# Kernel optimization log

Measured on AMD Instinct MI355X. Metric: run time of the kernel, lower is better.

## Reference

```python
"""Hybrid autoregressive decoder trunk of DEPTH post-norm (DeepNorm) layers.

Even layers: stick-breaking attention heads and multi-head latent attention (MLA) heads run as
parallel head groups (one combined input projection, outputs concatenated, one output projection).
Odd layers: short gated convolution mixer y = W_out(B * conv3(C * (W_in x))).
Every layer: macaron pair of half-step SwiGLU FFNs, one before and one after the token mixer.
Each sub-layer: x <- LayerNorm(alpha * x + sublayer(x)), alpha = (2*DEPTH)^(1/4).

Input  x: (BATCH, SEQ, D_MODEL) float32
Output  : (BATCH, SEQ, D_MODEL)
"""
import jax, jax.numpy as jnp
from jax import lax

D_MODEL = 1024
BATCH = 4
SEQ = 8192
DEPTH = 4

Q_BLOCK = 128
SB_HEADS = 8
SB_HEAD_DIM = 64
MLA_HEADS = 8
MLA_NOPE_DIM = 64
MLA_ROPE_DIM = 32
MLA_V_DIM = 64
MLA_Q_RANK = 768
MLA_KV_RANK = 256
ROPE_THETA = 10000.0
CONV_WIDTH = D_MODEL
CONV_K = 3
D_FF = 2816
LN_EPS = 1e-5
RMS_EPS = 1e-6
DEEPNORM_ALPHA = (2 * DEPTH) ** 0.25
DEEPNORM_BETA = (8 * DEPTH) ** -0.25
N_EVEN = (DEPTH + 1) // 2
N_ODD = DEPTH // 2
SB_WIDTH = SB_HEADS * SB_HEAD_DIM
MLA_WIDTH = MLA_HEADS * MLA_V_DIM
MIX_IN_SPLITS = (SB_WIDTH, 2 * SB_WIDTH, 3 * SB_WIDTH,
                 3 * SB_WIDTH + MLA_Q_RANK, 3 * SB_WIDTH + MLA_Q_RANK + MLA_KV_RANK)
MIX_IN_WIDTH = 3 * SB_WIDTH + MLA_Q_RANK + MLA_KV_RANK + MLA_ROPE_DIM


def layer_norm(x, g, b):
    xf = x.astype(jnp.float32)
    mu = jnp.mean(xf, -1, keepdims=True)
    var = jnp.mean(jnp.square(xf - mu), -1, keepdims=True)
    y = (xf - mu) * lax.rsqrt(var + LN_EPS) * g.astype(jnp.float32) + b.astype(jnp.float32)
    return y.astype(x.dtype)


def rms_norm(x, g):
    xf = x.astype(jnp.float32)
    y = xf * lax.rsqrt(jnp.mean(xf * xf, -1, keepdims=True) + RMS_EPS) * g.astype(jnp.float32)
    return y.astype(x.dtype)


def swiglu(x, w_gate, w_up, w_down):
    return (jax.nn.silu(x @ w_gate) * (x @ w_up)) @ w_down


def rope_tables(seq, dtype):
    inv_freq = ROPE_THETA ** (-jnp.arange(0, MLA_ROPE_DIM, 2, dtype=jnp.float32) / MLA_ROPE_DIM)
    ang = jnp.arange(seq, dtype=jnp.float32)[:, None] * inv_freq[None, :]
    return jnp.cos(ang).astype(dtype), jnp.sin(ang).astype(dtype)


def apply_rope(x, cos, sin):
    half = x.shape[-1] // 2
    x1, x2 = x[..., :half], x[..., half:]
    return jnp.concatenate([x1 * cos - x2 * sin, x2 * cos + x1 * sin], axis=-1)


def to_blocks(t):
    b, s = t.shape[:2]
    return t.reshape(b, s // Q_BLOCK, Q_BLOCK, *t.shape[2:]).swapaxes(0, 1)


def from_blocks(t):
    nb, b, qb = t.shape[:3]
    return t.swapaxes(0, 1).reshape(b, nb * qb, *t.shape[3:])


def stick_breaking_attention(q, k, v):
    """q, k, v: (B, S, H, d). Strictly causal stick-breaking attention, no positional encoding.
    A[t,s] = beta[t,s] * prod_{s<j<t} (1 - beta[t,j]), beta = sigmoid(q_t.k_s / sqrt(d))."""
    seq, d = q.shape[1], q.shape[-1]
    scale = d ** -0.5
    key_pos = jnp.arange(seq)

    def one_block(args):
        qb, blk = args
        q_pos = blk * Q_BLOCK + jnp.arange(Q_BLOCK)
        z = jnp.einsum('bqhd,bkhd->bhqk', qb, k, preferred_element_type=jnp.float32) * scale
        past = key_pos[None, :] < q_pos[:, None]
        log_beta = jax.nn.log_sigmoid(z)
        log_not = jnp.where(past, log_beta - z, 0.0)
        later = lax.cumsum(log_not, axis=3, reverse=True) - log_not
        w = jnp.where(past, jnp.exp(log_beta + later), 0.0)
        return jnp.einsum('bhqk,bkhd->bqhd', w.astype(v.dtype), v)

    out = lax.map(one_block, (to_blocks(q), jnp.arange(seq // Q_BLOCK)))
    return from_blocks(out)


def mla_attention(q_nope, q_rope, k_nope, k_rope, v):
    """q_nope, k_nope: (B,S,H,dn); q_rope: (B,S,H,dr); k_rope: (B,S,dr) shared by all heads;
    v: (B,S,H,dv). Causal softmax attention (self included)."""
    seq = q_nope.shape[1]
    scale = (MLA_NOPE_DIM + MLA_ROPE_DIM) ** -0.5
    key_pos = jnp.arange(seq)

    def one_block(args):
        qn, qr, blk = args
        q_pos = blk * Q_BLOCK + jnp.arange(Q_BLOCK)
        s = (jnp.einsum('bqhd,bkhd->bhqk', qn, k_nope, preferred_element_type=jnp.float32)
             + jnp.einsum('bqhr,bkr->bhqk', qr, k_rope, preferred_element_type=jnp.float32)) * scale
        s = jnp.where(key_pos[None, :] <= q_pos[:, None], s, -jnp.inf)
        p = jax.nn.softmax(s, axis=-1)
        return jnp.einsum('bhqk,bkhd->bqhd', p.astype(v.dtype), v)

    out = lax.map(one_block, (to_blocks(q_nope), to_blocks(q_rope), jnp.arange(seq // Q_BLOCK)))
    return from_blocks(out)


def attention_group_mixer(x, w_in, q_norm_g, w_uq, kv_norm_g, w_ukv, w_out, cos, sin):
    """Parallel head groups: stick-breaking (8 heads) | MLA (8 heads). x: (B,S,D)."""
    b, s, _ = x.shape
    q_sb, k_sb, v_sb, c_q, c_kv, k_rope = jnp.split(x @ w_in, MIX_IN_SPLITS, axis=-1)
    sb_shape = (b, s, SB_HEADS, SB_HEAD_DIM)
    out_sb = stick_breaking_attention(q_sb.reshape(sb_shape), k_sb.reshape(sb_shape),
                                      v_sb.reshape(sb_shape)).reshape(b, s, SB_WIDTH)
    q = (rms_norm(c_q, q_norm_g) @ w_uq).reshape(b, s, MLA_HEADS, MLA_NOPE_DIM + MLA_ROPE_DIM)
    q_nope = q[..., :MLA_NOPE_DIM]
    q_rope = apply_rope(q[..., MLA_NOPE_DIM:], cos[:, None, :], sin[:, None, :])
    kv = (rms_norm(c_kv, kv_norm_g) @ w_ukv).reshape(b, s, MLA_HEADS, MLA_NOPE_DIM + MLA_V_DIM)
    k_nope, v = kv[..., :MLA_NOPE_DIM], kv[..., MLA_NOPE_DIM:]
    k_rope = apply_rope(k_rope, cos, sin)
    out_mla = mla_attention(q_nope, q_rope, k_nope, k_rope, v).reshape(b, s, MLA_WIDTH)
    return jnp.concatenate([out_sb, out_mla], axis=-1) @ w_out


def short_conv_mixer(x, w_in, conv_w, w_out):
    """y = W_out(B * conv3(C * h)), [B, C, h] = x W_in; causal depthwise width-3 conv."""
    gate_b, gate_c, h = jnp.split(x @ w_in, 3, axis=-1)
    u = gate_c * h
    conv = lax.conv_general_dilated(
        u, conv_w[:, None, :], window_strides=(1,), padding=[(CONV_K - 1, 0)],
        dimension_numbers=('NWC', 'WIO', 'NWC'), feature_group_count=CONV_WIDTH)
    return (gate_b * conv) @ w_out


def _dense(key, shape, fan_in, scale=1.0):
    return jax.random.normal(key, shape, jnp.float32) * (scale * fan_in ** -0.5)


def setup_inputs(seed: int = 0) -> dict:
    key = jax.random.key(seed)
    ks = jax.random.split(key, 16)
    n = lambda k, shape: jax.random.normal(k, shape, jnp.float32)
    mix_out_in = SB_WIDTH + MLA_WIDTH
    return {
        "x": n(ks[0], (BATCH, SEQ, D_MODEL)),
        "ln_g": 1.0 + 0.02 * n(ks[1], (DEPTH, 3, D_MODEL)),
        "ln_b": 0.02 * n(ks[2], (DEPTH, 3, D_MODEL)),
        "ffn_w_gate": _dense(ks[3], (DEPTH, 2, D_MODEL, D_FF), D_MODEL),
        "ffn_w_up": _dense(ks[4], (DEPTH, 2, D_MODEL, D_FF), D_MODEL),
        "ffn_w_down": _dense(ks[5], (DEPTH, 2, D_FF, D_MODEL), D_FF, DEEPNORM_BETA),
        "mix_w_in": _dense(ks[6], (N_EVEN, D_MODEL, MIX_IN_WIDTH), D_MODEL),
        "mla_q_norm_g": 1.0 + 0.02 * n(ks[7], (N_EVEN, MLA_Q_RANK)),
        "mla_w_uq": _dense(ks[8], (N_EVEN, MLA_Q_RANK, MLA_HEADS * (MLA_NOPE_DIM + MLA_ROPE_DIM)), MLA_Q_RANK),
        "mla_kv_norm_g": 1.0 + 0.02 * n(ks[9], (N_EVEN, MLA_KV_RANK)),
        "mla_w_ukv": _dense(ks[10], (N_EVEN, MLA_KV_RANK, MLA_HEADS * (MLA_NOPE_DIM + MLA_V_DIM)), MLA_KV_RANK),
        "mix_w_out": _dense(ks[11], (N_EVEN, mix_out_in, D_MODEL), mix_out_in, DEEPNORM_BETA),
        "conv_w_in": _dense(ks[12], (N_ODD, D_MODEL, 3 * CONV_WIDTH), D_MODEL),
        "conv_w": _dense(ks[13], (N_ODD, CONV_K, CONV_WIDTH), CONV_K),
        "conv_w_out": _dense(ks[14], (N_ODD, CONV_WIDTH, D_MODEL), CONV_WIDTH, DEEPNORM_BETA),
    }


def reference(x, ln_g, ln_b, ffn_w_gate, ffn_w_up, ffn_w_down, mix_w_in, mla_q_norm_g, mla_w_uq,
              mla_kv_norm_g, mla_w_ukv, mix_w_out, conv_w_in, conv_w, conv_w_out):
    cos, sin = rope_tables(x.shape[1], x.dtype)
    for layer in range(DEPTH):
        j = layer // 2
        f1 = swiglu(x, ffn_w_gate[layer, 0], ffn_w_up[layer, 0], ffn_w_down[layer, 0])
        x = layer_norm(DEEPNORM_ALPHA * x + 0.5 * f1, ln_g[layer, 0], ln_b[layer, 0])
        if layer % 2 == 0:
            m = attention_group_mixer(x, mix_w_in[j], mla_q_norm_g[j], mla_w_uq[j], mla_kv_norm_g[j],
                                      mla_w_ukv[j], mix_w_out[j], cos, sin)
        else:
            m = short_conv_mixer(x, conv_w_in[j], conv_w[j], conv_w_out[j])
        x = layer_norm(DEEPNORM_ALPHA * x + m, ln_g[layer, 1], ln_b[layer, 1])
        f2 = swiglu(x, ffn_w_gate[layer, 1], ffn_w_up[layer, 1], ffn_w_down[layer, 1])
        x = layer_norm(DEEPNORM_ALPHA * x + 0.5 * f2, ln_g[layer, 2], ln_b[layer, 2])
    return x
```

## Files before the change

kernel.hip:

```cpp
#include <hip/hip_runtime.h>
#include <hip/hip_cooperative_groups.h>
#include <cstdio>
#include <cstdint>
#include <cmath>
namespace cg = cooperative_groups;
namespace pg8 {
#define PG8_LAS __attribute__((address_space(3)))
typedef unsigned short bf16_t;
typedef short bf16x8 __attribute__((ext_vector_type(8)));
typedef float f32x4 __attribute__((ext_vector_type(4)));
typedef unsigned u32x4 __attribute__((ext_vector_type(4)));
constexpr int BM = 256, BK = 64, HALF = 128, HTB = HALF * BK * 2  , STAGE_BYTES = 8 * HTB, NXCD = 8, WGM = 8;

__host__ __device__ __forceinline__ int lds_byte(int r, int c) { const int st = (r >> 4) * 2 + (c >> 5), rr = r & 15, cc = c & 31, ob = rr * 64 + cc * 2; return st * 1024 + (ob ^ (((ob >> 9) & 1) << 5)); }
__host__ __device__ __forceinline__ void stage_rc(int b, int& R, int& C) { const int st = b / 1024, sb = b % 1024, swz = sb ^ (((sb >> 9) & 1) << 5); R = (st >> 1) * 16 + swz / 64; C = (st & 1) * 32 + (swz % 64) / 2; }
__host__ __device__ __forceinline__ int perm32(int rho) { const int n = rho >> 4, i = rho & 15; return 8 * (i >> 2) + 4 * n + (i & 3); }

struct Unit { int pm, pn; };
struct Gemm { const bf16_t* A; const bf16_t* Bt; int M, N, K; };

struct StaticOrder {
    int nM, nN, nwg, G, c;
    __host__ __device__ void init(int M, int N, int G_, int c_) { nM = M / BM; nN = N / BM; nwg = nM * nN; G = G_; c = c_; }
    __host__ __device__ bool next(int i, Unit& u) const {
// ... 248 lines not shown
__device__ __forceinline__ int crow(int r, int hi) { return (r & 3) + 8 * (r >> 2) + 4 * hi; }
__device__ __forceinline__ bf16x8 packp(const f32x16& p, int b) { u32x4 w; w.x = cvtpk(p[b], p[b + 1]); w.y = cvtpk(p[b + 2], p[b + 3]); w.z = cvtpk(p[b + 4], p[b + 5]); w.w = cvtpk(p[b + 6], p[b + 7]); return __builtin_bit_cast(bf16x8, w); }
__device__ __forceinline__ bf16x8 vfrag(const LAS unsigned char* vp) { const s16x4 lo = vtr(vp), hi = vtr(vp + 512); return (bf16x8){lo[0], lo[1], lo[2], lo[3], hi[0], hi[1], hi[2], hi[3]}; }

constexpr int SEQ = 8192;
constexpr int KP = 208;
constexpr int MLA_KB = 64 * KP, MLA_STAGE = MLA_KB + 8192;

__device__ __forceinline__ void mla_unit(int b, int h, int qb, const bf16_t* Q, const bf16_t* KV, const bf16_t* KR, bf16_t* O, LAS unsigned char* lds) {
    int tid_l = threadIdx.x; asm volatile("" : "+v"(tid_l)); const int tid = tid_l, lane = tid & 63, r = lane & 31, hi = lane >> 5, wid = __builtin_amdgcn_readfirstlane(tid >> 6);
    const size_t rowbase = (size_t)b * SEQ; const int q0 = qb * 256;
    bf16x8 qf[6];
    { const bf16_t* qp = Q + (rowbase + q0 + wid * 32 + r) * 768 + h * 96 + hi * 8;
#pragma unroll
      for (int ks = 0; ks < 6; ++ks) qf[ks] = *(const bf16x8*)(qp + ks * 16); }
    const int NT = 4 * qb + 4;
    const int lrow = tid >> 3, lch = tid & 7;
    const bf16_t* kvsrc = KV + (rowbase + lrow) * 1024 + h * 128 + lch * 8;
    const int kdst = lrow * KP + lch * 16;
    const int vdst = MLA_KB + (lch >> 2) * 4096 + (lrow >> 3) * 512 + (lrow & 7) * 64 + (lch & 3) * 16;
    const int rrow = (tid & 255) >> 2, rch = tid & 3;
    const bf16_t* krsrc = KR + (rowbase + rrow) * 32 + rch * 8;
    const int rdst = rrow * KP + 128 + rch * 16;
    u32x4 kreg, vreg, rreg = {0u, 0u, 0u, 0u};
#define MLA_LOADT(t) do { kreg = *(const u32x4*)(kvsrc + (size_t)(t) * 65536); vreg = *(const u32x4*)(kvsrc + (size_t)(t) * 65536 + 64); if (tid < 256) rreg = *(const u32x4*)(krsrc + (size_t)(t) * 2048); } while (0)
#define MLA_STORET(s) do { *(LAS u32x4*)(lds + (s) * MLA_STAGE + kdst) = kreg; *(LAS u32x4*)(lds + (s) * MLA_STAGE + vdst) = vreg; if (tid < 256) *(LAS u32x4*)(lds + (s) * MLA_STAGE + rdst) = rreg; } while (0)
    MLA_LOADT(0); MLA_STORET(0); __syncthreads();
    float mx = -INFINITY, l = 0.f; f32x16 o0 = {}, o1 = {};
    const int ka = r * KP + hi * 16;
    const int va = MLA_KB + ((lane >> 4) & 1) * 32 + (lane & 3) * 8 + (4 * hi + ((lane & 15) >> 2)) * 64;
    for (int t = 0; t < NT; ++t) {
        const int st = t & 1; const bool more = (t + 1 < NT);
        if (more) MLA_LOADT(t + 1);
        const int jb = t - (NT - 4);
        const bool active = (jb < 0) || (64 * jb <= wid * 32 + 31);
        if (active) {
            const LAS unsigned char* Ks = lds + st * MLA_STAGE;
            f32x16 p0 = {}, p1 = {};
#pragma unroll
            for (int ks = 0; ks < 6; ++ks) {
                const bf16x8 a0 = *(const LAS bf16x8*)(Ks + ka + ks * 32), a1 = *(const LAS bf16x8*)(Ks + ka + 32 * KP + ks * 32);
                p0 = __builtin_amdgcn_mfma_f32_32x32x16_bf16(a0, qf[ks], p0, 0, 0, 0);
                p1 = __builtin_amdgcn_mfma_f32_32x32x16_bf16(a1, qf[ks], p1, 0, 0, 0);
            }
            if (jb >= 0) { const int qrel = wid * 32 + r, kb = 64 * jb + 4 * hi;
#pragma unroll
                for (int i = 0; i < 16; ++i) { const int kv = kb + (i & 3) + 8 * (i >> 2); if (kv > qrel) p0[i] = -INFINITY; if (kv + 32 > qrel) p1[i] = -INFINITY; } }
            float rm = fmaxf(p0[0], p1[0]);
#pragma unroll
            for (int i = 1; i < 16; ++i) rm = fmaxf(rm, fmaxf(p0[i], p1[i]));
            rm = fmaxf(rm, __shfl_xor(rm, 32));
            const float mn = fmaxf(mx, rm), alpha = __builtin_amdgcn_exp2f(mx - mn); mx = mn;
            float sum = 0.f;
#pragma unroll
            for (int i = 0; i < 16; ++i) { p0[i] = __builtin_amdgcn_exp2f(p0[i] - mn); p1[i] = __builtin_amdgcn_exp2f(p1[i] - mn); sum += p0[i] + p1[i]; }
            l = l * alpha + sum;
#pragma unroll
            for (int i = 0; i < 16; ++i) { o0[i] *= alpha; o1[i] *= alpha; }
            const bf16x8 pw0 = packp(p0, 0), pw1 = packp(p0, 8), pw2 = packp(p1, 0), pw3 = packp(p1, 8);
            const LAS unsigned char* vp = Ks + va;
            o0 = __builtin_amdgcn_mfma_f32_32x32x16_bf16(vfrag(vp), pw0, o0, 0, 0, 0);
            o1 = __builtin_amdgcn_mfma_f32_32x32x16_bf16(vfrag(vp + 4096), pw0, o1, 0, 0, 0);
            o0 = __builtin_amdgcn_mfma_f32_32x32x16_bf16(vfrag(vp + 1024), pw1, o0, 0, 0, 0);
            o1 = __builtin_amdgcn_mfma_f32_32x32x16_bf16(vfrag(vp + 4096 + 1024), pw1, o1, 0, 0, 0);
            o0 = __builtin_amdgcn_mfma_f32_32x32x16_bf16(vfrag(vp + 2048), pw2, o0, 0, 0, 0);
            o1 = __builtin_amdgcn_mfma_f32_32x32x16_bf16(vfrag(vp + 4096 + 2048), pw2, o1, 0, 0, 0);
            o0 = __builtin_amdgcn_mfma_f32_32x32x16_bf16(vfrag(vp + 3072), pw3, o0, 0, 0, 0);
            o1 = __builtin_amdgcn_mfma_f32_32x32x16_bf16(vfrag(vp + 4096 + 3072), pw3, o1, 0, 0, 0);
        }
        if (more) MLA_STORET(st ^ 1);
        __syncthreads();
    }
#undef MLA_LOADT
#undef MLA_STORET
    l += __shfl_xor(l, 32);
    const float inv = 1.0f / l;
    bf16_t* op = O + (rowbase + q0 + wid * 32 + r) * 1024 + 512 + h * 64 + 4 * hi;
#pragma unroll
    for (int g = 0; g < 4; ++g) {
        u32x2 w0, w1; w0.x = cvtpk(o0[4 * g] * inv, o0[4 * g + 1] * inv); w0.y = cvtpk(o0[4 * g + 2] * inv, o0[4 * g + 3] * inv);
        w1.x = cvtpk(o1[4 * g] * inv, o1[4 * g + 1] * inv); w1.y = cvtpk(o1[4 * g + 2] * inv, o1[4 * g + 3] * inv);
        *(u32x2*)(op + 8 * g) = w0; *(u32x2*)(op + 32 + 8 * g) = w1;
    }
}

__device__ __forceinline__ void sb_half(f32x16& p, float& carry, int kvb, int hi, int tq, bool diag) {
    float ln[16];
#pragma unroll
    for (int i = 0; i < 16; ++i) { const float y = p[i]; const float sp = fmaxf(y, 0.f) + __builtin_amdgcn_logf(1.0f + __builtin_amdgcn_exp2f(-fabsf(y)));
        float a = -sp, lb = y - sp;
        if (diag) { const bool valid = (kvb + crow(i, hi)) < tq; a = valid ? a : 0.f; lb = valid ? lb : -INFINITY; }
        ln[i] = a; p[i] = lb; }
    float T[4], PT[4];
#pragma unroll
    for (int g = 0; g < 4; ++g) { T[g] = (ln[4 * g] + ln[4 * g + 1]) + (ln[4 * g + 2] + ln[4 * g + 3]); PT[g] = __shfl_xor(T[g], 32); }
    float own[4], pin[5];
    own[3] = 0.f; own[2] = T[3]; own[1] = own[2] + T[2]; own[0] = own[1] + T[1];
    pin[4] = 0.f; pin[3] = PT[3]; pin[2] = pin[3] + PT[2]; pin[1] = pin[2] + PT[1]; pin[0] = pin[1] + PT[0];
#pragma unroll
    for (int g = 0; g < 4; ++g) { const float S = carry + own[g] + (hi == 0 ? pin[g] : pin[g + 1]);
        const float e3 = S, e2 = e3 + ln[4 * g + 3], e1 = e2 + ln[4 * g + 2], e0 = e1 + ln[4 * g + 1];
        p[4 * g + 3] = __builtin_amdgcn_exp2f(p[4 * g + 3] + e3); p[4 * g + 2] = __builtin_amdgcn_exp2f(p[4 * g + 2] + e2);
        p[4 * g + 1] = __builtin_amdgcn_exp2f(p[4 * g + 1] + e1); p[4 * g] = __builtin_amdgcn_exp2f(p[4 * g] + e0); }
    carry += own[0] + T[0] + pin[0];
}
__device__ __forceinline__ void sb_wave(int b, int h, int t0, const bf16_t* SBq, bf16_t* O, LAS unsigned char* Vs, int lane_in) {
    int lane = lane_in; asm volatile("" : "+v"(lane));
    const int r = lane & 31, hi = lane >> 5;
    const size_t rowbase = (size_t)b * SEQ;
    bf16x8 qf[4];
    { const bf16_t* qp = SBq + (rowbase + t0 + r) * 1536 + h * 64 + hi * 8;
#pragma unroll
      for (int ks = 0; ks < 4; ++ks) qf[ks] = *(const bf16x8*)(qp + ks * 16); }
    const bf16_t* Kh = SBq + rowbase * 1536 + 512 + h * 64 + hi * 8;
    const bf16_t* Vh = SBq + rowbase * 1536 + 1024 + h * 64;
    const int va = ((lane >> 4) & 1) * 32 + (lane & 3) * 8 + (4 * hi + ((lane & 15) >> 2)) * 64;
    const int tq = t0 + r, jd = t0 >> 6;
    float R = 0.f; f32x16 o0 = {}, o1 = {};
    for (int j = jd; j >= 0; --j) {
#pragma unroll
        for (int i = 0; i < 8; ++i) { const int row = i * 8 + (lane >> 3), ch = lane & 7;
            const u32x4 v = *(const u32x4*)(Vh + (size_t)(64 * j + row) * 1536 + ch * 8);
            *(LAS u32x4*)(Vs + (ch >> 2) * 4096 + (row >> 3) * 512 + (row & 7) * 64 + (ch & 3) * 16) = v; }
        f32x16 p0 = {}, p1 = {};
#pragma unroll
        for (int ks = 0; ks < 4; ++ks) {
            const bf16x8 a0 = *(const bf16x8*)(Kh + (size_t)(64 * j + r) * 1536 + ks * 16), a1 = *(const bf16x8*)(Kh + (size_t)(64 * j + 32 + r) * 1536 + ks * 16);
            p0 = __builtin_amdgcn_mfma_f32_32x32x16_bf16(a0, qf[ks], p0, 0, 0, 0);
            p1 = __builtin_amdgcn_mfma_f32_32x32x16_bf16(a1, qf[ks], p1, 0, 0, 0);
        }
        const bool diag = (j == jd);
        sb_half(p1, R, 64 * j + 32, hi, tq, diag);
        sb_half(p0, R, 64 * j, hi, tq, diag);
        const bf16x8 pw0 = packp(p0, 0), pw1 = packp(p0, 8), pw2 = packp(p1, 0), pw3 = packp(p1, 8);
        const LAS unsigned char* vp = Vs + va;
        o0 = __builtin_amdgcn_mfma_f32_32x32x16_bf16(vfrag(vp), pw0, o0, 0, 0, 0);
        o1 = __builtin_amdgcn_mfma_f32_32x32x16_bf16(vfrag(vp + 4096), pw0, o1, 0, 0, 0);
        o0 = __builtin_amdgcn_mfma_f32_32x32x16_bf16(vfrag(vp + 1024), pw1, o0, 0, 0, 0);
        o1 = __builtin_amdgcn_mfma_f32_32x32x16_bf16(vfrag(vp + 4096 + 1024), pw1, o1, 0, 0, 0);
        o0 = __builtin_amdgcn_mfma_f32_32x32x16_bf16(vfrag(vp + 2048), pw2, o0, 0, 0, 0);
        o1 = __builtin_amdgcn_mfma_f32_32x32x16_bf16(vfrag(vp + 4096 + 2048), pw2, o1, 0, 0, 0);
        o0 = __builtin_amdgcn_mfma_f32_32x32x16_bf16(vfrag(vp + 3072), pw3, o0, 0, 0, 0);
        o1 = __builtin_amdgcn_mfma_f32_32x32x16_bf16(vfrag(vp + 4096 + 3072), pw3, o1, 0, 0, 0);
        if (__all(R < -32.0f)) break;
    }
    bf16_t* op = O + (rowbase + t0 + r) * 1024 + h * 64 + 4 * hi;
#pragma unroll
    for (int g = 0; g < 4; ++g) {
        u32x2 w0, w1; w0.x = cvtpk(o0[4 * g], o0[4 * g + 1]); w0.y = cvtpk(o0[4 * g + 2], o0[4 * g + 3]);
        w1.x = cvtpk(o1[4 * g], o1[4 * g + 1]); w1.y = cvtpk(o1[4 * g + 2], o1[4 * g + 3]);
        *(u32x2*)(op + 8 * g) = w0; *(u32x2*)(op + 32 + 8 * g) = w1;
    }
}
constexpr int NWAVES = 8, NTHR = 512;
constexpr int M = 4 * SEQ, D = 1024, DFF = 2816, DEPTH = 4;
constexpr int LDS_BYTES = 147456;
constexpr size_t MiB = 1u << 20;
constexpr size_t WS_SSQ = 0, WS_COS = 1 * MiB, WS_SIN = 1 * MiB + 512 * 1024, WS_W = 2 * MiB, WS_XB = 170 * MiB, WS_H = 234 * MiB, WS_Q = 410 * MiB, WS_END = 458 * MiB;
constexpr size_t W_FFN = 8650752, W_FFN_D = 5767168, W_EVEN = 69206016, W_EVEN_SZ = 4784128, W_UQ = 2883584, W_UKV = 3473408, W_MOUT = 3735552, W_ODD = W_EVEN + 2 * W_EVEN_SZ, W_ODD_SZ = 4194304, W_COUT = 3145728;
constexpr float ALPHA = 1.681792830507429f;
constexpr float LOG2E = 1.4426950408889634f;

__device__ __forceinline__ unsigned f2bf(float f) { unsigned u = __builtin_bit_cast(unsigned, f); return (u + 0x7fffu + ((u >> 16) & 1u)) >> 16; }
__device__ __forceinline__ unsigned pk2(float lo, float hi) { return f2bf(lo) | (f2bf(hi) << 16); }
__device__ __forceinline__ float wave_sum(float v) {
#pragma unroll
    for (int o = 1; o < 64; o <<= 1) v += __shfl_xor(v, o);
    return v;
}
__device__ __forceinline__ void transpose_item(const float* W, int K, int N, bf16_t* WT, int k0, int n0, int drow0, const float* gk, LAS float* scr, int lane) {
#pragma unroll 8
    for (int i = 0; i < 32; ++i) { const int kk = 2 * i + (lane >> 5); float v = W[(size_t)(k0 + kk) * N + n0 + (lane & 31)]; if (gk) v *= gk[k0 + kk]; scr[kk * 33 + (lane & 31)] = v; }
    asm volatile("s_waitcnt lgkmcnt(0)" ::: "memory");
    const int c = lane & 7;
#pragma unroll
    for (int j = 0; j < 4; ++j) { const int n = (lane >> 3) + 8 * j; const LAS float* s = scr + (8 * c) * 33 + n;
        u32x4 o; o.x = pk2(s[0 * 33], s[1 * 33]); o.y = pk2(s[2 * 33], s[3 * 33]); o.z = pk2(s[4 * 33], s[5 * 33]); o.w = pk2(s[6 * 33], s[7 * 33]);
        *(u32x4*)(WT + (size_t)(drow0 + n) * K + k0 + 8 * c) = o; }
    asm volatile("s_waitcnt lgkmcnt(0)" ::: "memory");
}

struct Args { const float* in[15]; float* out; unsigned char* ws; float inv_freq[16]; int pad[2]; };

__global__ void __launch_bounds__(NTHR, 2) mega_fwd(Args a) {
    extern __shared__ __attribute__((aligned(16))) unsigned char lds_raw[];
    LAS unsigned char* lds = (LAS unsigned char*)lds_raw;
    cg::grid_group grid = cg::this_grid();
    const int tid = threadIdx.x, lane = tid & 63, wave = __builtin_amdgcn_readfirstlane(tid >> 6);
    const int G = gridDim.x, bx = blockIdx.x, vcu = (G % 8 == 0) ? (bx % 8) * (G / 8) + bx / 8 : bx;
    const int gw = vcu * NWAVES + wave, NGW = G * NWAVES;
    const float* x_in = a.in[0]; const float* ln_g = a.in[1]; const float* ln_b = a.in[2];
    const float* w_gate = a.in[3]; const float* w_up = a.in[4]; const float* w_down = a.in[5];
    const float* mix_w_in = a.in[6]; const float* q_norm_g = a.in[7]; const float* w_uq = a.in[8]; const float* kv_norm_g = a.in[9]; const float* w_ukv = a.in[10]; const float* mix_w_out = a.in[11];
    const float* conv_w_in = a.in[12]; const float* conv_w = a.in[13]; const float* conv_w_out = a.in[14];
    float* out = a.out; unsigned char* ws = a.ws;
    float* ssq_q = (float*)(ws + WS_SSQ); float* ssq_kv = ssq_q + M;
    float* cosT = (float*)(ws + WS_COS); float* sinT = (float*)(ws + WS_SIN);
    bf16_t* Wc = (bf16_t*)(ws + WS_W); bf16_t* XB = (bf16_t*)(ws + WS_XB); bf16_t* H = (bf16_t*)(ws + WS_H); bf16_t* Qb = (bf16_t*)(ws + WS_Q);
    bf16_t* SBb = H; bf16_t* CQ = H + (size_t)M * 1536; bf16_t* CKV = CQ + (size_t)M * 768; bf16_t* KR = CKV + (size_t)M * 256; bf16_t* AO = CQ; bf16_t* KVb = XB;
    bf16_t* Ub = H; bf16_t* GBb = H + (size_t)M * 1024; bf16_t* CA = XB;

    {
        LAS float* scr = (LAS float*)(lds + wave * 16384);
        constexpr int I_FFN = 1408, I_FFNLF = 3 * I_FFN, I_ALLFFN = 8 * I_FFNLF, I_MIN = 1296, I_UQ = 288, I_UKV = 128, I_MOUT = 512, I_EVEN = I_MIN + I_UQ + I_UKV + I_MOUT, I_CIN = 1536, I_COUT = 512, I_ODD = I_CIN + I_COUT;
        constexpr int NITEMS = I_ALLFFN + 2 * I_EVEN + 2 * I_ODD;
        for (int it = gw; it < NITEMS; it += NGW) {
            if (it < I_ALLFFN) {
                const int lf = it / I_FFNLF, r2 = it % I_FFNLF, which = r2 / I_FFN, item = r2 % I_FFN;
                bf16_t* wb = Wc + (size_t)lf * W_FFN;
                if (which < 2) { const int kb = item / 88, nb = item % 88;
                    transpose_item((which == 0 ? w_gate : w_up) + (size_t)lf * D * DFF, D, DFF, wb, 64 * kb, 32 * nb, 256 * (nb >> 2) + 32 * (nb & 3) + (which ? 128 : 0), nullptr, scr, lane); }
                else { const int kb = item / 32, nb = item % 32;
                    transpose_item(w_down + (size_t)lf * DFF * D, DFF, D, wb + W_FFN_D, 64 * kb, 32 * nb, 32 * nb, nullptr, scr, lane); }
            } else if (it < I_ALLFFN + 2 * I_EVEN) {
                const int r1 = it - I_ALLFFN, j = r1 / I_EVEN; int r2 = r1 % I_EVEN;
                bf16_t* wb = Wc + W_EVEN + (size_t)j * W_EVEN_SZ;
                if (r2 < I_MIN) { const int kb = r2 / 81, nb = r2 % 81; transpose_item(mix_w_in + (size_t)j * D * 2592, D, 2592, wb, 64 * kb, 32 * nb, 32 * nb, nullptr, scr, lane); continue; } r2 -= I_MIN;
                if (r2 < I_UQ) { const int kb = r2 / 24, nb = r2 % 24; transpose_item(w_uq + (size_t)j * 768 * 768, 768, 768, wb + W_UQ, 64 * kb, 32 * nb, 32 * nb, q_norm_g + j * 768, scr, lane); continue; } r2 -= I_UQ;
                if (r2 < I_UKV) { const int kb = r2 / 32, nb = r2 % 32; transpose_item(w_ukv + (size_t)j * 256 * 1024, 256, 1024, wb + W_UKV, 64 * kb, 32 * nb, 32 * nb, kv_norm_g + j * 256, scr, lane); continue; } r2 -= I_UKV;
                { const int kb = r2 / 32, nb = r2 % 32; transpose_item(mix_w_out + (size_t)j * D * D, D, D, wb + W_MOUT, 64 * kb, 32 * nb, 32 * nb, nullptr, scr, lane); }
            } else {
                const int r1 = it - I_ALLFFN - 2 * I_EVEN, j = r1 / I_ODD; int r2 = r1 % I_ODD;
                bf16_t* wb = Wc + W_ODD + (size_t)j * W_ODD_SZ;
                if (r2 < I_CIN) { const int kb = r2 / 96, nb = r2 % 96; int drow;
                    if (nb < 32) drow = 256 * (8 + (nb >> 3)) + 32 * (nb & 7);
                    else { const int c = (nb - 32) & 31; drow = 256 * (c >> 2) + 32 * (c & 3) + (nb >= 64 ? 128 : 0); }
                    transpose_item(conv_w_in + (size_t)j * D * 3072, D, 3072, wb, 64 * kb, 32 * nb, drow, nullptr, scr, lane); }
                else { r2 -= I_CIN; const int kb = r2 / 32, nb = r2 % 32; transpose_item(conv_w_out + (size_t)j * D * D, D, D, wb + W_COUT, 64 * kb, 32 * nb, 32 * nb, nullptr, scr, lane); }
            }
        }
        const int gt = vcu * NTHR + tid, NGT = G * NTHR;
        for (int i = gt; i < SEQ * 16; i += NGT) { const int pos = i >> 4, fi = i & 15; const float ang = (float)pos * a.inv_freq[fi];
            const double rev = (double)ang * 0.15915494309189535; const float fr = (float)(rev - floor(rev));
            cosT[i] = __builtin_amdgcn_cosf(fr); sinT[i] = __builtin_amdgcn_sinf(fr); }
        for (size_t i = gt; i < (size_t)M * D / 8; i += NGT) { const f32x4 v0 = ((const f32x4*)x_in)[2 * i], v1 = ((const f32x4*)x_in)[2 * i + 1];
            u32x4 o; o.x = pk2(v0[0], v0[1]); o.y = pk2(v0[2], v0[3]); o.z = pk2(v1[0], v1[1]); o.w = pk2(v1[2], v1[3]); ((u32x4*)XB)[i] = o; }
    }
    grid.sync();

    for (int l = 0; l < DEPTH; ++l) {
        const int j = l >> 1;
        for (int sub = 0; sub < 3; ++sub) {
            if (sub != 1) {
                const int lf = l * 2 + (sub >> 1);
                const bf16_t* wb = Wc + (size_t)lf * W_FFN;
                { pg8::Gemm g{XB, wb, M, 2 * DFF, D}; pg8::StaticOrder S; S.init(M, 2 * DFF, G, bx); pg8::EpiSwiGLU E{H, DFF};
                  pg8::gemm_phase<pg8::EpiSwiGLU, pg8::StaticOrder, PG8_ALIGN, PG8_SP2>(lds, g, S, E); }
                grid.sync();
                { pg8::Gemm g{H, wb + W_FFN_D, M, D, DFF}; pg8::StaticOrder S; S.init(M, D, G, bx); pg8::EpiResid E{(l == 0 && sub == 0) ? x_in : out, out, ALPHA, 0.5f};
                  pg8::gemm_phase<pg8::EpiResid, pg8::StaticOrder, PG8_ALIGN, PG8_SP2>(lds, g, S, E); }
                grid.sync();
            } else if ((l & 1) == 0) {
                const bf16_t* wb = Wc + W_EVEN + (size_t)j * W_EVEN_SZ;
                { pg8::Gemm g{XB, wb, M, 2816, D}; pg8::StaticOrder S; S.init(M, 2816, G, bx); pg8::EpiMixIn E{SBb, CQ, CKV, KR, ssq_q, ssq_kv, cosT, sinT, 0.125f * LOG2E};
                  pg8::gemm_phase<pg8::EpiMixIn, pg8::StaticOrder, PG8_ALIGN, PG8_SP2>(lds, g, S, E); }
                grid.sync();
                { pg8::Gemm g{CQ, wb + W_UQ, M, 768, 768}; pg8::StaticOrder S; S.init(M, 768, G, bx); pg8::EpiQ E{Qb, ssq_q, cosT, sinT, 0.10206207261596575f * LOG2E};
                  pg8::gemm_phase<pg8::EpiQ, pg8::StaticOrder, PG8_ALIGN, PG8_SP2>(lds, g, S, E); }
                { pg8::Gemm g{CKV, wb + W_UKV, M, 1024, 256}; pg8::StaticOrder S; S.init(M, 1024, G, G - 1 - bx); pg8::EpiKV E{KVb, ssq_kv};
                  pg8::gemm_phase<pg8::EpiKV, pg8::StaticOrder, PG8_ALIGN, PG8_SP2>(lds, g, S, E); }
                grid.sync();
                for (int i = 0; i * G + vcu < 1024; ++i) { const int L = i * G + vcu, bh = (L & 255) >> 3, s = L & 7, rd = L >> 8, qb = rd == 0 ? s : rd == 1 ? 15 - s : rd == 2 ? 16 + s : 31 - s;
                    sb_wave(bh >> 3, bh & 7, qb * 256 + wave * 32, SBb, AO, lds + wave * 8192, lane); }
                __syncthreads();
                for (int i = 0; i * G + vcu < 1024; ++i) { const int L = i * G + vcu, bh = (L & 255) >> 3, s = L & 7, rd = L >> 8, qb = rd == 0 ? s : rd == 1 ? 15 - s : rd == 2 ? 16 + s : 31 - s;
                    mla_unit(bh >> 3, bh & 7, qb, Qb, KVb, KR, AO, lds); }
                grid.sync();
                { pg8::Gemm g{AO, wb + W_MOUT, M, D, D}; pg8::StaticOrder S; S.init(M, D, G, bx); pg8::EpiResid E{out, out, ALPHA, 1.0f};
                  pg8::gemm_phase<pg8::EpiResid, pg8::StaticOrder, PG8_ALIGN, PG8_SP2>(lds, g, S, E); }
                grid.sync();
            } else {
                const bf16_t* wb = Wc + W_ODD + (size_t)j * W_ODD_SZ;
                { pg8::Gemm g{XB, wb, M, 3072, D}; pg8::StaticOrder S; S.init(M, 3072, G, bx); pg8::EpiConvIn E{Ub, GBb};
                  pg8::gemm_phase<pg8::EpiConvIn, pg8::StaticOrder, PG8_ALIGN, PG8_SP2>(lds, g, S, E); }
                grid.sync();
                { int tid_l = tid; asm volatile("" : "+v"(tid_l)); const float* cw = conv_w + (size_t)j * 3 * D; const int gt = vcu * NTHR + tid_l, NGT = G * NTHR;
                  for (int idx = gt; idx < M * 128; idx += NGT) { const int row = idx >> 7, c8 = (idx & 127) * 8, t = row & (SEQ - 1);
                    const u32x4 z4 = {0u, 0u, 0u, 0u};
                    const u32x4 u0 = *(const u32x4*)(Ub + (size_t)row * 1024 + c8), u1 = t >= 1 ? *(const u32x4*)(Ub + (size_t)(row - 1) * 1024 + c8) : z4, u2 = t >= 2 ? *(const u32x4*)(Ub + (size_t)(row - 2) * 1024 + c8) : z4;
                    const u32x4 gb = *(const u32x4*)(GBb + (size_t)row * 1024 + c8);
                    float o[8];
#pragma unroll
                    for (int e = 0; e < 8; ++e) { const int sh = (e & 1) * 16; const unsigned msk = 0xffffu;
                        const float fu0 = __builtin_bit_cast(float, ((u0[e >> 1] >> sh) & msk) << 16), fu1 = __builtin_bit_cast(float, ((u1[e >> 1] >> sh) & msk) << 16), fu2 = __builtin_bit_cast(float, ((u2[e >> 1] >> sh) & msk) << 16), fg = __builtin_bit_cast(float, ((gb[e >> 1] >> sh) & msk) << 16);
                        o[e] = fg * (cw[c8 + e] * fu2 + cw[D + c8 + e] * fu1 + cw[2 * D + c8 + e] * fu0); }
                    u32x4 w; w.x = pk2(o[0], o[1]); w.y = pk2(o[2], o[3]); w.z = pk2(o[4], o[5]); w.w = pk2(o[6], o[7]);
                    *(u32x4*)(CA + (size_t)row * 1024 + c8) = w; } }
                grid.sync();
                { pg8::Gemm g{CA, wb + W_COUT, M, D, D}; pg8::StaticOrder S; S.init(M, D, G, bx); pg8::EpiResid E{out, out, ALPHA, 1.0f};
                  pg8::gemm_phase<pg8::EpiResid, pg8::StaticOrder, PG8_ALIGN, PG8_SP2>(lds, g, S, E); }
                grid.sync();
            }
            { int lane_l = lane; asm volatile("" : "+v"(lane_l)); const int lane = lane_l; const float* gp = ln_g + (size_t)(l * 3 + sub) * D; const float* bp = ln_b + (size_t)(l * 3 + sub) * D;
              f32x4 gv[4], bv[4];
#pragma unroll
              for (int q = 0; q < 4; ++q) { gv[q] = ((const f32x4*)gp)[lane + 64 * q]; bv[q] = ((const f32x4*)bp)[lane + 64 * q]; }
              for (int m = gw; m < M; m += NGW) { f32x4* xr = (f32x4*)(out + (size_t)m * D) + lane; f32x4 v[4]; float s = 0.f;
#pragma unroll
                for (int q = 0; q < 4; ++q) { v[q] = xr[64 * q]; s += (v[q][0] + v[q][1]) + (v[q][2] + v[q][3]); }
                const float mean = wave_sum(s) * (1.0f / D); float s2 = 0.f;
#pragma unroll
                for (int q = 0; q < 4; ++q) { v[q] = v[q] - mean; s2 += (v[q][0] * v[q][0] + v[q][1] * v[q][1]) + (v[q][2] * v[q][2] + v[q][3] * v[q][3]); }
                const float rstd = 1.0f / sqrtf(wave_sum(s2) * (1.0f / D) + 1e-5f);
                u32x2* o8 = (u32x2*)(XB + (size_t)m * D) + lane;
#pragma unroll
                for (int q = 0; q < 4; ++q) { const f32x4 y = v[q] * rstd * gv[q] + bv[q]; xr[64 * q] = y; u32x2 w; w.x = pk2(y[0], y[1]); w.y = pk2(y[2], y[3]); o8[64 * q] = w; }
                if (lane == 0) { ssq_q[m] = 0.f; ssq_kv[m] = 0.f; } } }
            if (!(l == DEPTH - 1 && sub == 2)) grid.sync();
        }
    }
}

extern "C" void kernel_launch(void* const* d_in, const int* in_sizes, int n_in, void* d_out, int out_size, void* d_ws, size_t ws_size, hipStream_t stream) {
    static int grid = 0;
    if (grid == 0) {
        if (n_in != 15 || out_size != M * D || ws_size < WS_END) { fprintf(stderr, "kernel_launch: unexpected problem (n_in %d out %d ws %zu)\n", n_in, out_size, ws_size); grid = -1; return; }
        int dev = 0, cus = 0, per_cu = 0;
        hipGetDevice(&dev); hipDeviceGetAttribute(&cus, hipDeviceAttributeMultiprocessorCount, dev);
        if (hipFuncSetAttribute((const void*)mega_fwd, hipFuncAttributeMaxDynamicSharedMemorySize, LDS_BYTES) != hipSuccess) { fprintf(stderr, "kernel_launch: hipFuncSetAttribute failed\n"); grid = -1; return; }
        if (hipOccupancyMaxActiveBlocksPerMultiprocessor(&per_cu, (const void*)mega_fwd, NTHR, LDS_BYTES) != hipSuccess || per_cu < 1) { fprintf(stderr, "kernel_launch: occupancy query says %d\n", per_cu); per_cu = 1; }
        (void)hipGetLastError();
        grid = cus * 1;
    }
    if (grid < 0) return;
    Args a{};
    for (int i = 0; i < 15; ++i) a.in[i] = (const float*)d_in[i];
    a.out = (float*)d_out; a.ws = (unsigned char*)d_ws;
    for (int i = 0; i < 16; ++i) a.inv_freq[i] = powf(10000.0f, -(float)i / 16.0f);
    void* args[] = {&a};
    hipError_t e = hipLaunchCooperativeKernel((const void*)mega_fwd, dim3(grid), dim3(NTHR), args, LDS_BYTES, stream);
    if (e != hipSuccess) fprintf(stderr, "cooperative launch failed: %s (grid %d)\n", hipGetErrorString(e), grid);
}
```

Baseline: 8.405 ms.

## Replace grid.sync with hierarchical per-XCD atomic barrier

Swaps the cooperative-groups grid barrier for a custom two-level barrier. Blocks first count in per-XCD counters, then one leader per XCD arrives at a top-level counter, and the other blocks spin on a per-XCD generation word. The aim is to cut cross-die atomic traffic and barrier latency at the roughly twenty grid-wide syncs in the persistent kernel. The cost is an extra memset before each launch, spin-wait timeout logic, and a risk to correctness if the XCC_ID assumptions or the memory fences are wrong.

```diff
diff --git a/kernel.hip b/kernel.hip
--- a/kernel.hip
+++ b/kernel.hip
@@ -424,10 +424,79 @@
         *(u32x2*)(op + 8 * g) = w0; *(u32x2*)(op + 32 + 8 * g) = w1;
     }
 }
+#define XB_TMO      128
+#define XB_XCNT(j)  (256  + 64 * (j))
+#define XB_XSUB(j)  (1280 + 64 * (j))
+#define XB_XGEN(j)  (2304 + 64 * (j))
+#define XB_TOP      3328
+#define XB_TOPGEN   3392
+#define XCD_BAR_WORDS 3456
+#define XB_SPIN_CAP (1u << 18)
+
+__device__ __forceinline__ unsigned xb_ld(unsigned* p)              { return __hip_atomic_load(p, __ATOMIC_RELAXED, __HIP_MEMORY_SCOPE_AGENT); }
+__device__ __forceinline__ unsigned xb_add(unsigned* p, unsigned v) { return __hip_atomic_fetch_add(p, v, __ATOMIC_RELAXED, __HIP_MEMORY_SCOPE_AGENT); }
+__device__ __forceinline__ unsigned xb_xcc_id() { return (unsigned)__builtin_amdgcn_s_getreg((3 << 11) | 20) & 0xFu; }
+#define XB_SPIN(cond, bar) do { unsigned _sp = 0; while (cond) { __builtin_amdgcn_s_sleep(1); \
+    if ((++_sp & 255u) == 0u) { if (xb_ld(&(bar)[XB_TMO])) break; if (_sp > XB_SPIN_CAP) { atomicAdd(&(bar)[XB_TMO], 1u); break; } } } } while (0)
+
+struct XcdBarrier {
+    unsigned* bar; unsigned x;
+    volatile LAS unsigned* st;
+};
+
+__device__ __forceinline__ XcdBarrier xcd_barrier_post(unsigned* bar, volatile LAS unsigned* st) {
+    XcdBarrier b; b.bar = bar; b.x = xb_xcc_id(); b.st = st;
+    if (threadIdx.x == 0) (void)xb_add(&bar[XB_XCNT(b.x)], 1u);
+    return b;
+}
+__device__ __forceinline__ void xcd_barrier_complete(unsigned* bar, unsigned x, unsigned& nloc, unsigned& nx) {
+    const unsigned G = gridDim.x * gridDim.y * gridDim.z;
+    unsigned sum, cnt, mine, sp = 0u;
+    for (;;) {
+        sum = 0u; cnt = 0u; mine = 0u;
+#pragma unroll
+        for (unsigned j = 0; j < 16; ++j) { const unsigned c = xb_ld(&bar[XB_XCNT(j)]); sum += c; cnt += (c > 0u) ? 1u : 0u; mine = (j == x) ? c : mine; }
+        if (sum == G) break;
+        __builtin_amdgcn_s_sleep(1);
+        if ((++sp & 255u) == 0u) { if (xb_ld(&bar[XB_TMO])) break; if (sp > XB_SPIN_CAP) { atomicAdd(&bar[XB_TMO], 1u); break; } }
+    }
+    nloc = mine > 0u ? mine : 1u; nx = cnt > 0u ? cnt : 1u;
+}
+
+__device__ __forceinline__ void xcd_barrier(const XcdBarrier& b) {
+    asm volatile("s_waitcnt vmcnt(0)" ::: "memory");
+    __syncthreads();
+    if (threadIdx.x == 0) {
+        unsigned* bar = b.bar;
+        __builtin_amdgcn_s_waitcnt(0);
+        unsigned nloc = b.st[0], nx = b.st[1];
+        if (nloc == 0u) { xcd_barrier_complete(bar, b.x, nloc, nx); b.st[0] = nloc; b.st[1] = nx; }
+        const unsigned old = xb_add(&bar[XB_XSUB(b.x)], 1u);
+        const unsigned gen = old / nloc;
+        if (old + 1u == (gen + 1u) * nloc) {
+            __builtin_amdgcn_fence(__ATOMIC_RELEASE, "agent");
+            asm volatile("s_waitcnt vmcnt(0)" ::: "memory");
+            const unsigned og = xb_add(&bar[XB_TOP], 1u);
+            const unsigned tg = og / nx;
+            if (og + 1u == (tg + 1u) * nx) xb_add(&bar[XB_TOPGEN], 1u);
+            else XB_SPIN(xb_ld(&bar[XB_TOPGEN]) == tg, bar);
+            __builtin_amdgcn_fence(__ATOMIC_ACQUIRE, "agent");
+            xb_add(&bar[XB_XGEN(b.x)], 1u);
+            asm volatile("s_waitcnt vmcnt(0)" ::: "memory");
+        } else {
+            XB_SPIN(xb_ld(&bar[XB_XGEN(b.x)]) == gen, bar);
+            __builtin_amdgcn_fence(__ATOMIC_ACQUIRE, "agent");
+            asm volatile("s_waitcnt vmcnt(0)" ::: "memory");
+        }
+    }
+    __syncthreads();
+}
+
 constexpr int NWAVES = 8, NTHR = 512;
 constexpr int M = 4 * SEQ, D = 1024, DFF = 2816, DEPTH = 4;
 constexpr int LDS_BYTES = 147456;
 constexpr size_t MiB = 1u << 20;
+constexpr size_t WS_BAR = 512 * 1024, WS_BAR_BYTES = 16384; constexpr int MISC_OFF = 131072 + 320;
 constexpr size_t WS_SSQ = 0, WS_COS = 1 * MiB, WS_SIN = 1 * MiB + 512 * 1024, WS_W = 2 * MiB, WS_XB = 170 * MiB, WS_H = 234 * MiB, WS_Q = 410 * MiB, WS_END = 458 * MiB;
 constexpr size_t W_FFN = 8650752, W_FFN_D = 5767168, W_EVEN = 69206016, W_EVEN_SZ = 4784128, W_UQ = 2883584, W_UKV = 3473408, W_MOUT = 3735552, W_ODD = W_EVEN + 2 * W_EVEN_SZ, W_ODD_SZ = 4194304, W_COUT = 3145728;
 constexpr float ALPHA = 1.681792830507429f;
@@ -461,6 +530,9 @@
     const int tid = threadIdx.x, lane = tid & 63, wave = __builtin_amdgcn_readfirstlane(tid >> 6);
     const int G = gridDim.x, bx = blockIdx.x, vcu = (G % 8 == 0) ? (bx % 8) * (G / 8) + bx / 8 : bx;
     const int gw = vcu * NWAVES + wave, NGW = G * NWAVES;
+    if (tid < 64) ((LAS unsigned*)(lds + 131072))[tid * 2] = 0u, ((LAS unsigned*)(lds + 131072))[tid * 2 + 1] = 0u;
+    __syncthreads();
+    XcdBarrier xbar = xcd_barrier_post((unsigned*)(a.ws + WS_BAR), (volatile LAS unsigned*)(lds + MISC_OFF) + 8);
     const float* x_in = a.in[0]; const float* ln_g = a.in[1]; const float* ln_b = a.in[2];
     const float* w_gate = a.in[3]; const float* w_up = a.in[4]; const float* w_down = a.in[5];
     const float* mix_w_in = a.in[6]; const float* q_norm_g = a.in[7]; const float* w_uq = a.in[8]; const float* kv_norm_g = a.in[9]; const float* w_ukv = a.in[10]; const float* mix_w_out = a.in[11];
@@ -518,34 +590,34 @@
                 const bf16_t* wb = Wc + (size_t)lf * W_FFN;
                 { pg8::Gemm g{XB, wb, M, 2 * DFF, D}; pg8::StaticOrder S; S.init(M, 2 * DFF, G, bx); pg8::EpiSwiGLU E{H, DFF};
                   pg8::gemm_phase<pg8::EpiSwiGLU, pg8::StaticOrder, PG8_ALIGN, PG8_SP2>(lds, g, S, E); }
-                grid.sync();
+                xcd_barrier(xbar);
                 { pg8::Gemm g{H, wb + W_FFN_D, M, D, DFF}; pg8::StaticOrder S; S.init(M, D, G, bx); pg8::EpiResid E{(l == 0 && sub == 0) ? x_in : out, out, ALPHA, 0.5f};
                   pg8::gemm_phase<pg8::EpiResid, pg8::StaticOrder, PG8_ALIGN, PG8_SP2>(lds, g, S, E); }
-                grid.sync();
+                xcd_barrier(xbar);
             } else if ((l & 1) == 0) {
                 const bf16_t* wb = Wc + W_EVEN + (size_t)j * W_EVEN_SZ;
                 { pg8::Gemm g{XB, wb, M, 2816, D}; pg8::StaticOrder S; S.init(M, 2816, G, bx); pg8::EpiMixIn E{SBb, CQ, CKV, KR, ssq_q, ssq_kv, cosT, sinT, 0.125f * LOG2E};
                   pg8::gemm_phase<pg8::EpiMixIn, pg8::StaticOrder, PG8_ALIGN, PG8_SP2>(lds, g, S, E); }
-                grid.sync();
+                xcd_barrier(xbar);
                 { pg8::Gemm g{CQ, wb + W_UQ, M, 768, 768}; pg8::StaticOrder S; S.init(M, 768, G, bx); pg8::EpiQ E{Qb, ssq_q, cosT, sinT, 0.10206207261596575f * LOG2E};
                   pg8::gemm_phase<pg8::EpiQ, pg8::StaticOrder, PG8_ALIGN, PG8_SP2>(lds, g, S, E); }
                 { pg8::Gemm g{CKV, wb + W_UKV, M, 1024, 256}; pg8::StaticOrder S; S.init(M, 1024, G, G - 1 - bx); pg8::EpiKV E{KVb, ssq_kv};
                   pg8::gemm_phase<pg8::EpiKV, pg8::StaticOrder, PG8_ALIGN, PG8_SP2>(lds, g, S, E); }
-                grid.sync();
+                xcd_barrier(xbar);
                 for (int i = 0; i * G + vcu < 1024; ++i) { const int L = i * G + vcu, bh = (L & 255) >> 3, s = L & 7, rd = L >> 8, qb = rd == 0 ? s : rd == 1 ? 15 - s : rd == 2 ? 16 + s : 31 - s;
                     sb_wave(bh >> 3, bh & 7, qb * 256 + wave * 32, SBb, AO, lds + wave * 8192, lane); }
                 __syncthreads();
                 for (int i = 0; i * G + vcu < 1024; ++i) { const int L = i * G + vcu, bh = (L & 255) >> 3, s = L & 7, rd = L >> 8, qb = rd == 0 ? s : rd == 1 ? 15 - s : rd == 2 ? 16 + s : 31 - s;
                     mla_unit(bh >> 3, bh & 7, qb, Qb, KVb, KR, AO, lds); }
-                grid.sync();
+                xcd_barrier(xbar);
                 { pg8::Gemm g{AO, wb + W_MOUT, M, D, D}; pg8::StaticOrder S; S.init(M, D, G, bx); pg8::EpiResid E{out, out, ALPHA, 1.0f};
                   pg8::gemm_phase<pg8::EpiResid, pg8::StaticOrder, PG8_ALIGN, PG8_SP2>(lds, g, S, E); }
-                grid.sync();
+                xcd_barrier(xbar);
             } else {
                 const bf16_t* wb = Wc + W_ODD + (size_t)j * W_ODD_SZ;
                 { pg8::Gemm g{XB, wb, M, 3072, D}; pg8::StaticOrder S; S.init(M, 3072, G, bx); pg8::EpiConvIn E{Ub, GBb};
                   pg8::gemm_phase<pg8::EpiConvIn, pg8::StaticOrder, PG8_ALIGN, PG8_SP2>(lds, g, S, E); }
-                grid.sync();
+                xcd_barrier(xbar);
                 { int tid_l = tid; asm volatile("" : "+v"(tid_l)); const float* cw = conv_w + (size_t)j * 3 * D; const int gt = vcu * NTHR + tid_l, NGT = G * NTHR;
                   for (int idx = gt; idx < M * 128; idx += NGT) { const int row = idx >> 7, c8 = (idx & 127) * 8, t = row & (SEQ - 1);
                     const u32x4 z4 = {0u, 0u, 0u, 0u};
@@ -558,10 +630,10 @@
                         o[e] = fg * (cw[c8 + e] * fu2 + cw[D + c8 + e] * fu1 + cw[2 * D + c8 + e] * fu0); }
                     u32x4 w; w.x = pk2(o[0], o[1]); w.y = pk2(o[2], o[3]); w.z = pk2(o[4], o[5]); w.w = pk2(o[6], o[7]);
                     *(u32x4*)(CA + (size_t)row * 1024 + c8) = w; } }
-                grid.sync();
+                xcd_barrier(xbar);
                 { pg8::Gemm g{CA, wb + W_COUT, M, D, D}; pg8::StaticOrder S; S.init(M, D, G, bx); pg8::EpiResid E{out, out, ALPHA, 1.0f};
                   pg8::gemm_phase<pg8::EpiResid, pg8::StaticOrder, PG8_ALIGN, PG8_SP2>(lds, g, S, E); }
-                grid.sync();
+                xcd_barrier(xbar);
             }
             { int lane_l = lane; asm volatile("" : "+v"(lane_l)); const int lane = lane_l; const float* gp = ln_g + (size_t)(l * 3 + sub) * D; const float* bp = ln_b + (size_t)(l * 3 + sub) * D;
               f32x4 gv[4], bv[4];
@@ -578,7 +650,7 @@
 #pragma unroll
                 for (int q = 0; q < 4; ++q) { const f32x4 y = v[q] * rstd * gv[q] + bv[q]; xr[64 * q] = y; u32x2 w; w.x = pk2(y[0], y[1]); w.y = pk2(y[2], y[3]); o8[64 * q] = w; }
                 if (lane == 0) { ssq_q[m] = 0.f; ssq_kv[m] = 0.f; } } }
-            if (!(l == DEPTH - 1 && sub == 2)) grid.sync();
+            if (!(l == DEPTH - 1 && sub == 2)) xcd_barrier(xbar);
         }
     }
 }
@@ -599,6 +671,7 @@
     for (int i = 0; i < 15; ++i) a.in[i] = (const float*)d_in[i];
     a.out = (float*)d_out; a.ws = (unsigned char*)d_ws;
     for (int i = 0; i < 16; ++i) a.inv_freq[i] = powf(10000.0f, -(float)i / 16.0f);
+    (void)hipMemsetAsync((char*)d_ws + WS_BAR, 0, WS_BAR_BYTES, stream);
     void* args[] = {&a};
     hipError_t e = hipLaunchCooperativeKernel((const void*)mega_fwd, dim3(grid), dim3(NTHR), args, LDS_BYTES, stream);
     if (e != hipSuccess) fprintf(stderr, "cooperative launch failed: %s (grid %d)\n", hipGetErrorString(e), grid);
```

New measurement: 7.731 ms. 8.0% less time.
